# Optimization experiments

Measured on AMD Instinct MI355X. Metric: run time of the kernel, lower is better.

## Reference

```python
"""One inference step of a conditioned hybrid decoder trunk (retention + GLA parallel head groups, SwiGLU FFN).

Each layer:
  mod = silu(c) @ w_ada + b_ada -> (shift1, scale1, gate1, shift2, scale2, gate2), one set per sequence
  h   = RMSNorm(x) * (1 + scale1) + shift1
  one combined input projection h @ w_in, columns split into
      retention group: q, k (4 heads x 128), v, output gate (4 heads x 128)
      GLA group      : q, k (4 heads x 64),  v, output gate (4 heads x 128), low-rank gate input (16)
  retention: rotary on q/k, fixed per-head decay gamma_h = 1 - 2^(-5-h), chunkwise-recurrent form
  GLA: per-token per-channel decay alpha_t = exp(logsigmoid(W2 W1 h + b) / 16), chunked form
  per-head RMSNorm, swish output gate, concat of both groups, one output projection
  x = x + gate1 * mix;  x = x + gate2 * SwiGLU(RMSNorm(x) * (1 + scale2) + shift2)
final RMSNorm.

Inputs:
  x_prompt  (BATCH, SEQ, D_MODEL), positions 0..SEQ-1, starting from zero state
  x_sample  (DEC_BATCH, DEC_SEQ, D_MODEL), positions PAST_LEN..PAST_LEN+DEC_SEQ-1
  state_ret (DEPTH, DEC_BATCH, RET_HEADS, RET_QK_DIM, RET_V_DIM)  retention state after PAST_LEN tokens
  state_gla (DEPTH, DEC_BATCH, GLA_HEADS, GLA_QK_DIM, GLA_V_DIM)  GLA state after PAST_LEN tokens
  c_prompt (BATCH, D_MODEL), c_sample (DEC_BATCH, D_MODEL)
  weights stacked with a leading DEPTH axis.
Returns the tuple:
  (y_prompt          (BATCH, SEQ, D_MODEL),
   y_sample          (DEC_BATCH, DEC_SEQ, D_MODEL),
   state_ret_prompt  (DEPTH, BATCH, RET_HEADS, RET_QK_DIM, RET_V_DIM),
   state_gla_prompt  (DEPTH, BATCH, GLA_HEADS, GLA_QK_DIM, GLA_V_DIM),
   state_ret_sample  (DEPTH, DEC_BATCH, RET_HEADS, RET_QK_DIM, RET_V_DIM),
   state_gla_sample  (DEPTH, DEC_BATCH, GLA_HEADS, GLA_QK_DIM, GLA_V_DIM))
"""
import jax, jax.numpy as jnp
from jax import lax
import numpy as np

D_MODEL = 1024
BATCH = 8
SEQ = 2048
DEPTH = 1
DEC_BATCH = 128
DEC_SEQ = 8
PAST_LEN = 16384

RET_HEADS = 4
RET_QK_DIM = 128
RET_V_DIM = D_MODEL // 2 // RET_HEADS
RET_WIDTH = RET_HEADS * RET_V_DIM
GLA_HEADS = 4
GLA_V_DIM = D_MODEL // 2 // GLA_HEADS
GLA_QK_DIM = GLA_V_DIM // 2
GLA_WIDTH = GLA_HEADS * GLA_V_DIM
GLA_GATE_RANK = 16
GLA_GATE_NORMALIZER = 16.0
MIX_WIDTH = RET_WIDTH + GLA_WIDTH
D_FF = -(-8 * D_MODEL // (3 * 256)) * 256
IN_SPLITS = (RET_HEADS * RET_QK_DIM, RET_HEADS * RET_QK_DIM, RET_WIDTH, RET_WIDTH,
             GLA_HEADS * GLA_QK_DIM, GLA_HEADS * GLA_QK_DIM, GLA_WIDTH, GLA_WIDTH, GLA_GATE_RANK)
IN_DIM = sum(IN_SPLITS)
RET_CHUNK = 128
GLA_CHUNK = 64
ROPE_BASE = 10000.0
EPS = 1e-6


def rmsnorm(x, gain):
    xf = x.astype(jnp.float32)
    y = xf * lax.rsqrt(jnp.mean(xf * xf, axis=-1, keepdims=True) + EPS)
    return (y * gain.astype(jnp.float32)).astype(x.dtype)


def rotary(x, pos):
    half = x.shape[-1] // 2
    inv = ROPE_BASE ** (-jnp.arange(half, dtype=jnp.float32) / half)
    ang = pos.astype(jnp.float32)[:, None] * inv[None, :]
    cos, sin = jnp.cos(ang), jnp.sin(ang)
    x1, x2 = x[..., :half], x[..., half:]
    return jnp.concatenate([x1 * cos - x2 * sin, x1 * sin + x2 * cos], axis=-1)


def to_chunks(a, chunk):
    B, H, L, d = a.shape
    return a.reshape(B, H, L // chunk, chunk, d).transpose(2, 0, 1, 3, 4)


def from_chunks(a):
    N, B, H, C, d = a.shape
    return a.transpose(1, 2, 0, 3, 4).reshape(B, H, N * C, d)


def retention_chunked(q, k, v, s0, log_gamma, chunk):
    """S_t = gamma S_{t-1} + k_t^T v_t, o_t = q_t S_t (exact chunkwise form).
    q,k: (B,H,L,dk) v: (B,H,L,dv) s0: (B,H,dk,dv) log_gamma: (H,)"""
    idx = jnp.arange(chunk, dtype=jnp.float32)
    lg = log_gamma[:, None]
    diff = idx[:, None] - idx[None, :]
    causal = diff >= 0
    decay_mat = jnp.where(causal[None], jnp.exp(lg[:, :, None] * jnp.where(causal, diff, 0.0)[None]), 0.0)
    q_dec = jnp.exp(lg * (idx + 1.0))[None, :, :, None]
    k_dec = jnp.exp(lg * (chunk - 1.0 - idx))[None, :, :, None]
    g_chunk = jnp.exp(log_gamma * chunk)[None, :, None, None]

    def step(s, inp):
        qi, ki, vi = inp
        att = jnp.einsum('bhid,bhjd->bhij', qi, ki) * decay_mat[None]
        o = jnp.einsum('bhij,bhjv->bhiv', att, vi) + jnp.einsum('bhid,bhdv->bhiv', qi * q_dec, s)
        s = s * g_chunk + jnp.einsum('bhjd,bhjv->bhdv', ki * k_dec, vi)
        return s, o

    s, o = lax.scan(step, s0, (to_chunks(q, chunk), to_chunks(k, chunk), to_chunks(v, chunk)))
    return from_chunks(o), s


def gla_chunked(q, k, v, g, s0, chunk):
    """S_t = diag(exp(g_t)) S_{t-1} + k_t^T v_t, o_t = q_t S_t (exact chunked form).
    q,k,g: (B,H,L,dk) with g <= 0, v: (B,H,L,dv), s0: (B,H,dk,dv)"""
    causal = jnp.tril(jnp.ones((chunk, chunk), dtype=bool))[None, None, :, :, None]

    def step(s, inp):
        qi, ki, vi, gi = inp
        b = jnp.cumsum(gi, axis=2)
        rel = jnp.where(causal, b[:, :, :, None, :] - b[:, :, None, :, :], -jnp.inf)
        att = jnp.einsum('bhid,bhjd,bhijd->bhij', qi, ki, jnp.exp(rel))
        o = jnp.einsum('bhij,bhjv->bhiv', att, vi) + jnp.einsum('bhid,bhdv->bhiv', qi * jnp.exp(b), s)
        b_last = b[:, :, -1:, :]
        s = s * jnp.exp(b_last[:, :, 0, :])[..., None] + jnp.einsum('bhjd,bhjv->bhdv', ki * jnp.exp(b_last - b), vi)
        return s, o

    s, o = lax.scan(step, s0, (to_chunks(q, chunk), to_chunks(k, chunk), to_chunks(v, chunk), to_chunks(g, chunk)))
    return from_chunks(o), s


def split_heads(a, n_heads):
    B, L, W = a.shape
    return a.reshape(B, L, n_heads, W // n_heads).transpose(0, 2, 1, 3).astype(jnp.float32)


def head_norm(o, gain):
    B, H, L, d = o.shape
    o = o.transpose(0, 2, 1, 3)
    o = o * lax.rsqrt(jnp.mean(o * o, axis=-1, keepdims=True) + EPS)
    return (o * gain.reshape(H, d).astype(jnp.float32)).reshape(B, L, H * d)


def hybrid_layer(x, c, s_ret, s_gla, pos, ret_chunk, gla_chunk,
                 w_ada, b_ada, mix_norm, w_in, w_gk_up, b_gk_up, ret_norm, gla_norm,
                 w_out, ffn_norm, w_gate_up, w_down):
    dt = x.dtype
    mod = jax.nn.silu(c) @ w_ada + b_ada
    sh1, sc1, gt1, sh2, sc2, gt2 = jnp.split(mod[:, None, :], 6, axis=-1)

    h = rmsnorm(x, mix_norm) * (1.0 + sc1) + sh1
    proj = h @ w_in
    cuts = [int(v) for v in np.cumsum(IN_SPLITS)[:-1]]
    q_r, k_r, v_r, g_r, q_g, k_g, v_g, g_g, lr = jnp.split(proj, cuts, axis=-1)

    q_r = rotary(split_heads(q_r, RET_HEADS), pos)
    k_r = rotary(split_heads(k_r, RET_HEADS), pos) * (RET_QK_DIM ** -0.5)
    log_gamma = jnp.log1p(-jnp.exp2(-5.0 - jnp.arange(RET_HEADS, dtype=jnp.float32)))
    o_r, s_ret_new = retention_chunked(q_r, k_r, split_heads(v_r, RET_HEADS),
                                       s_ret.astype(jnp.float32), log_gamma, ret_chunk)
    o_r = head_norm(o_r, ret_norm) * jax.nn.silu(g_r.astype(jnp.float32))

    gk = jax.nn.log_sigmoid((lr @ w_gk_up + b_gk_up).astype(jnp.float32)) / GLA_GATE_NORMALIZER
    q_g = split_heads(q_g, GLA_HEADS) * (GLA_QK_DIM ** -0.5)
    o_g, s_gla_new = gla_chunked(q_g, split_heads(k_g, GLA_HEADS), split_heads(v_g, GLA_HEADS),
                                 split_heads(gk, GLA_HEADS), s_gla.astype(jnp.float32), gla_chunk)
    o_g = head_norm(o_g, gla_norm) * jax.nn.silu(g_g.astype(jnp.float32))

    mix = jnp.concatenate([o_r, o_g], axis=-1).astype(dt) @ w_out
    x = x + gt1 * mix

    h2 = rmsnorm(x, ffn_norm) * (1.0 + sc2) + sh2
    a, b = jnp.split(h2 @ w_gate_up, 2, axis=-1)
    x = x + gt2 * ((jax.nn.silu(a) * b) @ w_down)
    return x, s_ret_new, s_gla_new


def setup_inputs(seed: int = 0) -> dict:
    key = jax.random.key(seed)
    ks = jax.random.split(key, 20)
    f32 = jnp.float32
    n = lambda k, shape, s: jax.random.normal(k, shape, f32) * s
    return {
        "x_prompt": n(ks[0], (BATCH, SEQ, D_MODEL), 1.0),
        "x_sample": n(ks[1], (DEC_BATCH, DEC_SEQ, D_MODEL), 1.0),
        "state_ret": n(ks[2], (DEPTH, DEC_BATCH, RET_HEADS, RET_QK_DIM, RET_V_DIM), 0.1),
        "state_gla": n(ks[3], (DEPTH, DEC_BATCH, GLA_HEADS, GLA_QK_DIM, GLA_V_DIM), 0.1),
        "c_prompt": n(ks[4], (BATCH, D_MODEL), 1.0),
        "c_sample": n(ks[5], (DEC_BATCH, D_MODEL), 1.0),
        "w_ada": n(ks[6], (DEPTH, D_MODEL, 6 * D_MODEL), 0.5 * D_MODEL ** -0.5),
        "b_ada": n(ks[7], (DEPTH, 6 * D_MODEL), 0.01),
        "mix_norm": 1.0 + n(ks[8], (DEPTH, D_MODEL), 0.02),
        "w_in": n(ks[9], (DEPTH, D_MODEL, IN_DIM), D_MODEL ** -0.5),
        "w_gk_up": n(ks[10], (DEPTH, GLA_GATE_RANK, GLA_HEADS * GLA_QK_DIM), GLA_GATE_RANK ** -0.5),
        "b_gk_up": n(ks[11], (DEPTH, GLA_HEADS * GLA_QK_DIM), 0.01),
        "ret_norm": 1.0 + n(ks[12], (DEPTH, RET_WIDTH), 0.02),
        "gla_norm": 1.0 + n(ks[13], (DEPTH, GLA_WIDTH), 0.02),
        "w_out": n(ks[14], (DEPTH, MIX_WIDTH, D_MODEL), MIX_WIDTH ** -0.5),
        "ffn_norm": 1.0 + n(ks[15], (DEPTH, D_MODEL), 0.02),
        "w_gate_up": n(ks[16], (DEPTH, D_MODEL, 2 * D_FF), D_MODEL ** -0.5),
        "w_down": n(ks[17], (DEPTH, D_FF, D_MODEL), D_FF ** -0.5),
        "final_norm": 1.0 + n(ks[18], (D_MODEL,), 0.02),
    }


def reference(x_prompt, x_sample, state_ret, state_gla, c_prompt, c_sample,
              w_ada, b_ada, mix_norm, w_in, w_gk_up, b_gk_up, ret_norm, gla_norm,
              w_out, ffn_norm, w_gate_up, w_down, final_norm):
    pos_prompt = jnp.arange(SEQ, dtype=jnp.int32)
    pos_sample = PAST_LEN + jnp.arange(DEC_SEQ, dtype=jnp.int32)
    L_p = x_prompt.shape[1]
    L_s = x_sample.shape[1]
    ret_chunk_p = min(RET_CHUNK, L_p)
    gla_chunk_p = min(GLA_CHUNK, L_p)
    zero_ret = jnp.zeros((x_prompt.shape[0], RET_HEADS, RET_QK_DIM, RET_V_DIM), jnp.float32)
    zero_gla = jnp.zeros((x_prompt.shape[0], GLA_HEADS, GLA_QK_DIM, GLA_V_DIM), jnp.float32)

    hp, hs = x_prompt, x_sample
    ret_p, gla_p, ret_s, gla_s = [], [], [], []
    for l in range(DEPTH):
        params = (w_ada[l], b_ada[l], mix_norm[l], w_in[l], w_gk_up[l], b_gk_up[l], ret_norm[l],
                  gla_norm[l], w_out[l], ffn_norm[l], w_gate_up[l], w_down[l])
        hp, sr, sg = hybrid_layer(hp, c_prompt, zero_ret, zero_gla, pos_prompt,
                                  ret_chunk_p, gla_chunk_p, *params)
        ret_p.append(sr)
        gla_p.append(sg)
        hs, sr, sg = hybrid_layer(hs, c_sample, state_ret[l], state_gla[l], pos_sample,
                                  L_s, L_s, *params)
        ret_s.append(sr)
        gla_s.append(sg)

    y_prompt = rmsnorm(hp, final_norm)
    y_sample = rmsnorm(hs, final_norm)
    state_ret_prompt = jnp.stack(ret_p)
    state_gla_prompt = jnp.stack(gla_p)
    state_ret_sample = jnp.stack(ret_s)
    state_gla_sample = jnp.stack(gla_s)
    return (y_prompt, y_sample, state_ret_prompt, state_gla_prompt, state_ret_sample, state_gla_sample)
```

## Files before the change

### kernel.hip

```cpp
#include <hip/hip_runtime.h>
#include <hip/hip_cooperative_groups.h>
#include <cstdio>
#include <cstdint>
namespace cg = cooperative_groups;

constexpr int NTOKP = 16384, NTOK = 17408, DM = 1024, NPROJ = 3840, DFF = 2816, MODW = 6144;
__device__ __forceinline__ int row_seq(int row) { return row < NTOKP ? (row >> 11) : 8 + ((row - NTOKP) >> 3); }
__device__ __forceinline__ int row_rope(int row) { return row < NTOKP ? (row & 2047) : 2048 + ((row - NTOKP) & 7); }
namespace pg8 {
#define PG8_LAS __attribute__((address_space(3)))
typedef unsigned short bf16_t;
typedef short bf16x8 __attribute__((ext_vector_type(8)));
typedef float f32x4 __attribute__((ext_vector_type(4)));
typedef unsigned u32x4 __attribute__((ext_vector_type(4)));
constexpr int BM = 256, BK = 64, HALF = 128, HTB = HALF * BK * 2  , STAGE_BYTES = 8 * HTB, NXCD = 8, WGM = 8;

__host__ __device__ __forceinline__ int lds_byte(int r, int c) { const int st = (r >> 4) * 2 + (c >> 5), rr = r & 15, cc = c & 31, ob = rr * 64 + cc * 2; return st * 1024 + (ob ^ (((ob >> 9) & 1) << 5)); }
__host__ __device__ __forceinline__ void stage_rc(int b, int& R, int& C) { const int st = b / 1024, sb = b % 1024, swz = sb ^ (((sb >> 9) & 1) << 5); R = (st >> 1) * 16 + swz / 64; C = (st & 1) * 32 + (swz % 64) / 2; }
__host__ __device__ __forceinline__ int perm32(int rho) { const int n = rho >> 4, i = rho & 15; return 8 * (i >> 2) + 4 * n + (i & 3); }

struct Unit { int pm, pn, k0, nt; };
struct Gemm { const bf16_t* A; const bf16_t* Bt; int M, N, K; };

struct StaticOrder {
// ... 264 lines not shown
        const v4u a = *(const v4u*)(g + (size_t)(2 * jp) * gp + v8 * 8), b = *(const v4u*)(g + (size_t)(2 * jp + 1) * gp + v8 * 8);
#pragma unroll
        for (int e = 0; e < 4; ++e) {
            *(LAS unsigned*)(l + (v8 * 8 + 2 * e) * ls + 2 * jp) = (a[e] & 0xffffu) | (b[e] << 16);
            *(LAS unsigned*)(l + (v8 * 8 + 2 * e + 1) * ls + 2 * jp) = (a[e] >> 16) | (b[e] & 0xffff0000u);
        }
    }
}

struct Frame {
    const float *x_p, *x_s, *st_ret, *st_gla, *c_p, *c_s, *w_ada, *b_ada, *mix_norm, *w_in, *w_gk, *b_gk, *ret_norm, *gla_norm, *w_out, *ffn_norm, *w_gu, *w_dn, *fin_norm;
    float* out; unsigned char* ws;
    bf16 *WIN, *WOUT, *WGU, *WDN, *H, *MIX, *PROJ, *HID, *SRET, *SGLA; float *MOD, *RC, *RS, *UR, *UG, *BL;
};

__device__ __forceinline__ void p0_transpose_item(const float* W, int ldw, bf16* WT, int K, int kind, int item, LAS float* scr) {
    const int t = threadIdx.x, nkt = K / 256, nt = item / nkt, kt = item % nkt, r0 = nt * 64;
    int src0 = r0, valid = 64;
    if (kind == 0) { if (r0 < 1024) { const int pn = r0 >> 8, within = r0 & 255, bj = within >> 7, hl = (within & 127) >> 6; src0 = pn * 256 + hl * 128 + bj * 64; }
                     else { valid = 3600 - r0; valid = valid < 0 ? 0 : (valid > 64 ? 64 : valid); } }
    else if (kind == 1) { const int pn = r0 >> 8, within = r0 & 255, bj = within >> 7, idx = within & 127; src0 = bj * DFF + pn * 128 + idx; }
    const int c4 = (t & 15) * 4;
    f32x4 v[8];
#pragma unroll
    for (int i = 0; i < 8; ++i) { const int kk = (t >> 4) + 32 * i; v[i] = (f32x4){0.f, 0.f, 0.f, 0.f};
        if (c4 < valid) v[i] = __builtin_nontemporal_load((const f32x4*)(W + (size_t)(kt * 256 + kk) * ldw + src0 + c4)); }
#pragma unroll
    for (int i = 0; i < 8; ++i) { const int kk = (t >> 4) + 32 * i;
        scr[(c4 + 0) * 264 + kk] = v[i][0]; scr[(c4 + 1) * 264 + kk] = v[i][1]; scr[(c4 + 2) * 264 + kk] = v[i][2]; scr[(c4 + 3) * 264 + kk] = v[i][3]; }
    __syncthreads();
#pragma unroll
    for (int i = 0; i < 4; ++i) { const int c = t + NTHR * i, n = c >> 5, k8 = (c & 31) * 8;
        const f32x4 a = *(const LAS f32x4*)(scr + n * 264 + k8), b = *(const LAS f32x4*)(scr + n * 264 + k8 + 4);
        v4u w; w.x = pk2(a[0], a[1]); w.y = pk2(a[2], a[3]); w.z = pk2(b[0], b[1]); w.w = pk2(b[2], b[3]);
        *(v4u*)(WT + (size_t)(r0 + n) * K + kt * 256 + k8) = w; }
    __syncthreads();
}
__device__ __forceinline__ void p0_mod_slab(const Frame& F, int slab, LAS float* red) {
    const int t = threadIdx.x, lane = t & 63, w = __builtin_amdgcn_readfirstlane(t >> 6), l15 = lane & 15, quad = lane >> 4;
    f32x4 acc[9][2];
#pragma unroll
    for (int rt = 0; rt < 9; ++rt) { acc[rt][0] = (f32x4){0.f, 0.f, 0.f, 0.f}; acc[rt][1] = acc[rt][0]; }
#pragma unroll 1
    for (int ks = 0; ks < 4; ++ks) {
        const int k0 = w * 128 + ks * 32 + quad * 8;
        bf16x8 bfr[2];
#pragma unroll
        for (int ct = 0; ct < 2; ++ct) { const float* wp = F.w_ada + (size_t)k0 * MODW + slab * 32 + ct * 16 + l15; v4u p;
            p.x = pk2(__builtin_nontemporal_load(wp), __builtin_nontemporal_load(wp + MODW)); p.y = pk2(__builtin_nontemporal_load(wp + 2 * MODW), __builtin_nontemporal_load(wp + 3 * MODW));
            p.z = pk2(__builtin_nontemporal_load(wp + 4 * MODW), __builtin_nontemporal_load(wp + 5 * MODW)); p.w = pk2(__builtin_nontemporal_load(wp + 6 * MODW), __builtin_nontemporal_load(wp + 7 * MODW));
            bfr[ct] = __builtin_bit_cast(bf16x8, p); }
// ... 14 lines not shown
        __syncthreads();
    }
    for (int i = t; i < 18 * 256; i += NTHR) { const int tile = i >> 8, ln = (i >> 2) & 63, r = i & 3, rt = tile >> 1, ct = tile & 1;
        const int row = rt * 16 + (ln >> 4) * 4 + r, col = slab * 32 + ct * 16 + (ln & 15);
        if (row < 136) F.MOD[(size_t)row * MODW + col] = red[i] + F.b_ada[col]; }
    __syncthreads();
}
__device__ __forceinline__ void p0_prologue(const Frame& F, LAS unsigned char* lds) {
    const int G = gridDim.x, bx = blockIdx.x;
    LAS float* scr = (LAS float*)lds;
    for (int idx = bx * NTHR + threadIdx.x; idx < ROPE_ROWS * 64; idx += G * NTHR) { const int p = idx >> 6, j = idx & 63; const int pos = p < 2048 ? p : 16384 + (p - 2048);
        const float inv = (float)exp2(-(double)j * (13.287712379549449 / 64.0)); const float ang = (float)pos * inv;
        double rev = (double)ang * 0.15915494309189535; rev -= __builtin_rint(rev); const float fr = (float)rev;
        F.RC[idx] = __builtin_amdgcn_cosf(fr); F.RS[idx] = __builtin_amdgcn_sinf(fr); }
    for (int s = bx; s < 192; s += G) p0_mod_slab(F, s, scr);
    constexpr int N_IN = 60 * 4, N_OUT = 16 * 4, N_GU = 88 * 4, N_DN = 16 * 11;
    for (int it = (bx + G - (192 % G)) % G; it < N_IN + N_OUT + N_GU + N_DN; it += G) {
        if (it < N_IN) p0_transpose_item(F.w_in, 3600, F.WIN, DM, 0, it, scr);
        else if (it < N_IN + N_OUT) p0_transpose_item(F.w_out, DM, F.WOUT, DM, 2, it - N_IN, scr);
        else if (it < N_IN + N_OUT + N_GU) p0_transpose_item(F.w_gu, 2 * DFF, F.WGU, DM, 1, it - N_IN - N_OUT, scr);
        else p0_transpose_item(F.w_dn, DM, F.WDN, DFF, 2, it - N_IN - N_OUT - N_GU, scr);
    }
}
template <bool MODULATE> __device__ __forceinline__ void norm_phase(const float* xp, const float* xs, const float* gain, const float* mod, int shi, int sci, bf16* H, float* Y,
                                                                    const float* parts, int nparts, const float* gate) {
    const int lane = threadIdx.x & 63, gw = blockIdx.x * 8 + (threadIdx.x >> 6), nw = gridDim.x * 8;
    f32x4 g[4];
#pragma unroll
    for (int i = 0; i < 4; ++i) g[i] = *(const f32x4*)(gain + 4 * lane + 256 * i);
    for (int row = gw; row < NTOK; row += nw) {
        const float* x = row < NTOKP ? xp + (size_t)row * DM : xs + (size_t)(row - NTOKP) * DM;
        f32x4 v[4];
#pragma unroll
        for (int i = 0; i < 4; ++i) v[i] = *(const f32x4*)(x + 4 * lane + 256 * i);
        if (nparts > 0 && row >= NTOKP) {
            const float* gp = gate + (size_t)row_seq(row) * MODW; const float* pp = parts + (size_t)(row - NTOKP) * DM;
#pragma unroll
// ... 138 lines not shown
            for (int n0 = 0; n0 < 32; n0 += 4) { f32x4 u[4][2], bl[4][2];
#pragma unroll
                for (int k = 0; k < 4; ++k) { u[k][0] = *(const f32x4*)(U + (size_t)(n0 + k) * 8192); u[k][1] = *(const f32x4*)(U + (size_t)(n0 + k) * 8192 + 4);
                    bl[k][0] = *(const f32x4*)(BLp + (n0 + k) * 64); bl[k][1] = *(const f32x4*)(BLp + (n0 + k) * 64 + 4); }
#pragma unroll
                for (int k = 0; k < 4; ++k) { v4u o; o.x = pk2(S[0], S[1]); o.y = pk2(S[2], S[3]); o.z = pk2(S[4], S[5]); o.w = pk2(S[6], S[7]);
                    *(v4u*)(Sp + (size_t)(n0 + k) * 8192) = o;
#pragma unroll
                    for (int e = 0; e < 8; ++e) S[e] = __expf(bl[k][e >> 2][e & 3]) * S[e] + u[k][e >> 2][e & 3]; } }
            float* so = F.out + O_SGP + (size_t)bh * 8192;
#pragma unroll
            for (int e = 0; e < 8; ++e) so[(d8 + e) * 128 + v] = S[e];
        }
    }
}
template <int DK, bool GLA> __device__ __forceinline__ void sample_item(const Frame& F, int bs, int h, LAS unsigned char* lds) {
    const int t = threadIdx.x, lane = t & 63, w = t >> 6;
    LAS float* qs = (LAS float*)lds;
    LAS float* ks = qs + 8 * DK;
    LAS float* dc = ks + 8 * DK;
    LAS float* vs = dc + 8 * DK;
    LAS float* part = vs + 8 * 128;
    LAS float* lrs = part + 4 * 8 * 128;
    constexpr int DPT = DK / 4;
    const int v = t & 127, dq = t >> 7, d0 = dq * DPT;
    const float* S0 = (GLA ? F.st_gla : F.st_ret) + (size_t)(bs * 4 + h) * DK * 128;
    float* So = F.out + (GLA ? O_SGS : O_SRS) + (size_t)(bs * 4 + h) * DK * 128;
    float S[DPT];
#pragma unroll
    for (int i = 0; i < DPT; ++i) S[i] = __builtin_nontemporal_load(S0 + (d0 + i) * 128 + v);
    const size_t row0 = (size_t)NTOKP + bs * 8;
    const int qcol = GLA ? C_QG + h * 64 : C_QR + h * 128, kcol = GLA ? C_KG + h * 64 : C_KR + h * 128;
    const int vcol = GLA ? C_VG + h * 128 : C_VR + h * 128, gcol = GLA ? C_GG + h * 128 : C_GR + h * 128;
    for (int idx = t; idx < 8 * DK; idx += NTHR) { const int tok = idx / DK, d = idx % DK;
        qs[idx] = bf2f(F.PROJ[(row0 + tok) * NPROJ + qcol + d]); ks[idx] = bf2f(F.PROJ[(row0 + tok) * NPROJ + kcol + d]); }
    for (int idx = t; idx < 8 * 128; idx += NTHR) { const int tok = idx >> 7, v = idx & 127; vs[idx] = bf2f(F.PROJ[(row0 + tok) * NPROJ + vcol + v]); }
    if (GLA) { if (t < 128) lrs[t] = bf2f(F.PROJ[(row0 + (t >> 4)) * NPROJ + C_LR + (t & 15)]); }
    __syncthreads();
    if (GLA) { const int tok = t >> 6, d = t & 63; float z = F.b_gk[h * 64 + d];
#pragma unroll
        for (int r = 0; r < 16; ++r) z += lrs[tok * 16 + r] * F.w_gk[r * 256 + h * 64 + d];
        dc[t] = __expf(logsig16(z));
        __syncthreads(); }
    const float gam = 1.0f - exp2f(-5.0f - (float)h);
#pragma unroll
    for (int tok = 0; tok < 8; ++tok) { const float vv = vs[tok * 128 + v]; float po = 0.f;
#pragma unroll
        for (int i4 = 0; i4 < DPT; i4 += 4) {
            const f32x4 kk = *(const LAS f32x4*)(ks + tok * DK + d0 + i4), qq = *(const LAS f32x4*)(qs + tok * DK + d0 + i4);
            f32x4 dd = (f32x4){gam, gam, gam, gam}; if (GLA) dd = *(const LAS f32x4*)(dc + tok * DK + d0 + i4);
#pragma unroll
            for (int e = 0; e < 4; ++e) { S[i4 + e] = dd[e] * S[i4 + e] + kk[e] * vv; po += qq[e] * S[i4 + e]; } }
        part[(dq * 8 + tok) * 128 + v] = po; }
#pragma unroll
    for (int i = 0; i < DPT; ++i) __builtin_nontemporal_store(S[i], So + (d0 + i) * 128 + v);
    __syncthreads();
    { const int tok = w; const size_t row = row0 + tok; const float* gain = (GLA ? F.gla_norm : F.ret_norm) + h * 128;
      float o[2];
#pragma unroll
      for (int q = 0; q < 2; ++q) { const int vv = lane + 64 * q; o[q] = part[(0 * 8 + tok) * 128 + vv] + part[(1 * 8 + tok) * 128 + vv] + part[(2 * 8 + tok) * 128 + vv] + part[(3 * 8 + tok) * 128 + vv]; }
      const float ss = wave_sum(o[0] * o[0] + o[1] * o[1]);
      const float rstd = rsqrtf(ss * (1.0f / 128.0f) + 1e-6f);
#pragma unroll
      for (int q = 0; q < 2; ++q) { const int vv = lane + 64 * q; const float g = bf2f(F.PROJ[row * NPROJ + gcol + vv]);
          F.MIX[row * DM + (GLA ? 512 : 0) + h * 128 + vv] = f2bf(o[q] * rstd * gain[vv] * silu_f(g)); } }
    __syncthreads();
}
__device__ __forceinline__ void ret_pass2(const Frame& F, int item, LAS unsigned char* lds) {
    const int b = item >> 6, h = (item >> 4) & 3, n = item & 15;
    const int t = threadIdx.x, lane = t & 63, w = __builtin_amdgcn_readfirstlane(t >> 6), l15 = lane & 15, quad = lane >> 4;
    LAS bf16* Qs = (LAS bf16*)lds; LAS bf16* Ks = Qs + 128 * 136; LAS bf16* Vt = Ks + 128 * 136; LAS bf16* St = Vt + 128 * 136;
    const size_t row0 = (size_t)b * 2048 + n * 128;
    tile_g2l<128, 16>(F.PROJ + row0 * NPROJ + C_QR + h * 128, NPROJ, Qs, 136);
    tile_g2l<128, 16>(F.PROJ + row0 * NPROJ + C_KR + h * 128, NPROJ, Ks, 136);
    tile_g2l<128, 16>(F.SRET + (size_t)((b * 4 + h) * 16 + n) * 16384, 128, St, 136);
    tile_g2l<128, 16>(F.PROJ + row0 * NPROJ + C_VR + h * 128, NPROJ, Vt, 136);
    __syncthreads();
    const float lg2 = log1pf(-exp2f(-5.0f - (float)h)) * 1.4426950408889634f;
    const int i0 = 16 * w;
    bf16x8 qa[4];
#pragma unroll
    for (int ks = 0; ks < 4; ++ks) qa[ks] = frag(Qs, i0 + l15, ks * 32 + quad * 8, 136);
    f32x4 acc[8];
#pragma unroll
    for (int vt = 0; vt < 8; ++vt) { acc[vt] = (f32x4){0.f, 0.f, 0.f, 0.f};
#pragma unroll
        for (int ks = 0; ks < 4; ++ks) acc[vt] = MFMA16(qa[ks], frag(St, 16 * vt + l15, ks * 32 + quad * 8, 136), acc[vt]); }
// ... 13 lines not shown
#pragma unroll
        for (int r = 0; r < 4; ++r) { const int diff = (i0 + quad * 4 + r) - (16 * jt + l15);
            const float val = diff >= 0 ? sv[r] * __builtin_amdgcn_exp2f(lg2 * (float)diff) : 0.f;
            At[(quad * 4 + r) * 136 + 16 * jt + l15] = f2bf(val); }
    }
    asm volatile("s_waitcnt lgkmcnt(0)" ::: "memory");
    const int nks = (w >> 1) + 1;
    for (int ks = 0; ks < nks; ++ks) { const bf16x8 aa = frag(At, l15, ks * 32 + quad * 8, 136);
#pragma unroll
        for (int vt = 0; vt < 8; ++vt) acc[vt] = MFMA16(aa, frag_tr(Vt, ks * 32, 16 * vt, 136, lane), acc[vt]); }
    f32x4 ss = (f32x4){0.f, 0.f, 0.f, 0.f};
#pragma unroll
    for (int vt = 0; vt < 8; ++vt) ss += acc[vt] * acc[vt];
#pragma unroll
    for (int r = 0; r < 4; ++r) { float v = ss[r]; v += __shfl_xor(v, 1); v += __shfl_xor(v, 2); v += __shfl_xor(v, 4); v += __shfl_xor(v, 8); ss[r] = rsqrtf(v * (1.0f / 128.0f) + 1e-6f); }
#pragma unroll
    for (int vt = 0; vt < 8; ++vt) { const int col = h * 128 + 16 * vt + l15; const float gn = F.ret_norm[col];
#pragma unroll
        for (int r = 0; r < 4; ++r) { const size_t row = row0 + i0 + quad * 4 + r; const float g = bf2f(F.PROJ[row * NPROJ + C_GR + col]);
            F.MIX[row * DM + col] = f2bf(acc[vt][r] * ss[r] * gn * silu_f(g)); } }
    __syncthreads();
}
__device__ __forceinline__ void gla_pass2(const Frame& F, int item, LAS unsigned char* lds) {
    const int b = item >> 7, h = (item >> 5) & 3, n = item & 31;
    const int t = threadIdx.x, lane = t & 63, w = __builtin_amdgcn_readfirstlane(t >> 6), l15 = lane & 15, quad = lane >> 4;
    LAS bf16* Qs = (LAS bf16*)lds;
    LAS bf16* Ks = Qs + 64 * 72;
    LAS bf16* Vt = Ks + 64 * 72;
    LAS bf16* St = Vt + 64 * 136;
    LAS bf16* Aw = St + 128 * 72;
    LAS float* bcum = (LAS float*)(lds + 73728);
    LAS float* lrs = bcum + 4096;
    LAS float* tot = lrs + 1024;
    LAS float* ssx = tot + 512;
    const size_t row0 = (size_t)b * 2048 + n * 64;
    tile_g2l<64, 16>(F.PROJ + row0 * NPROJ + C_VG + h * 128, NPROJ, Vt, 136);
    tile_g2l<128, 8>(F.SGLA + (size_t)((b * 4 + h) * 32 + n) * 8192, 64, St, 72);
    gla_gk_cumsum(F, h, row0, bcum, lrs, tot);
    { const int i = t >> 3, d8 = (t & 7) * 8;
      const v4u q = *(const v4u*)(F.PROJ + (row0 + i) * NPROJ + C_QG + h * 64 + d8), k = *(const v4u*)(F.PROJ + (row0 + i) * NPROJ + C_KG + h * 64 + d8);
      const f32x4 b0 = *(const LAS f32x4*)(bcum + i * 64 + d8), b1 = *(const LAS f32x4*)(bcum + i * 64 + d8 + 4);
      v4u qo, ko;
#pragma unroll
      for (int e = 0; e < 4; ++e) { const float ba = e < 2 ? b0[2 * e] : b1[2 * e - 4], bb = e < 2 ? b0[2 * e + 1] : b1[2 * e - 3];
          const float ea = __expf(ba), eb = __expf(bb);
          qo[e] = pk2(bf2f(q[e] & 0xffffu) * ea, bf2f(q[e] >> 16) * eb);
          ko[e] = pk2(bf2f(k[e] & 0xffffu) * __builtin_amdgcn_rcpf(ea), bf2f(k[e] >> 16) * __builtin_amdgcn_rcpf(eb)); }
      *(LAS v4u*)(Qs + i * 72 + d8) = qo; *(LAS v4u*)(Ks + i * 72 + d8) = ko; }
    __syncthreads();
    const int rt = w & 3, vh = w >> 2, i0 = 16 * rt;
// ... 18 lines not shown
    }
    asm volatile("s_waitcnt lgkmcnt(0)" ::: "memory");
    const int nks = (rt >> 1) + 1;
    for (int ks = 0; ks < nks; ++ks) { const bf16x8 aa = frag(At, l15, ks * 32 + quad * 8, 72);
#pragma unroll
        for (int v4 = 0; v4 < 4; ++v4) acc[v4] = MFMA16(aa, frag_tr(Vt, ks * 32, 16 * (vh * 4 + v4), 136, lane), acc[v4]); }
    f32x4 ss = (f32x4){0.f, 0.f, 0.f, 0.f};
#pragma unroll
    for (int v4 = 0; v4 < 4; ++v4) ss += acc[v4] * acc[v4];
#pragma unroll
    for (int r = 0; r < 4; ++r) { float v = ss[r]; v += __shfl_xor(v, 1); v += __shfl_xor(v, 2); v += __shfl_xor(v, 4); v += __shfl_xor(v, 8); ss[r] = v; }
    if (l15 == 0) { ssx[w * 16 + quad * 4 + 0] = ss[0]; ssx[w * 16 + quad * 4 + 1] = ss[1]; ssx[w * 16 + quad * 4 + 2] = ss[2]; ssx[w * 16 + quad * 4 + 3] = ss[3]; }
    __syncthreads();
#pragma unroll
    for (int r = 0; r < 4; ++r) ss[r] = rsqrtf((ssx[w * 16 + quad * 4 + r] + ssx[(w ^ 4) * 16 + quad * 4 + r]) * (1.0f / 128.0f) + 1e-6f);
#pragma unroll
    for (int v4 = 0; v4 < 4; ++v4) { const int hv = h * 128 + 16 * (vh * 4 + v4) + l15; const float gn = F.gla_norm[hv];
#pragma unroll
        for (int r = 0; r < 4; ++r) { const size_t row = row0 + i0 + quad * 4 + r; const float g = bf2f(F.PROJ[row * NPROJ + C_GG + hv]);
            F.MIX[row * DM + 512 + hv] = f2bf(acc[v4][r] * ss[r] * gn * silu_f(g)); } }
    __syncthreads();
}
#define XB_TMO      128
#define XB_XCNT(j)  (256  + 64 * (j))
#define XB_XSUB(j)  (1280 + 64 * (j))
#define XB_XGEN(j)  (2304 + 64 * (j))
#define XB_TOP      3328
#define XB_TOPGEN   3392
#define XCD_BAR_WORDS 3456
#define XB_SPIN_CAP (1u << 18)

__device__ __forceinline__ unsigned xb_ld(unsigned* p)              { return __hip_atomic_load(p, __ATOMIC_RELAXED, __HIP_MEMORY_SCOPE_AGENT); }
__device__ __forceinline__ unsigned xb_add(unsigned* p, unsigned v) { return __hip_atomic_fetch_add(p, v, __ATOMIC_RELAXED, __HIP_MEMORY_SCOPE_AGENT); }
__device__ __forceinline__ unsigned xb_xcc_id() { return (unsigned)__builtin_amdgcn_s_getreg((3 << 11) | 20) & 0xFu; }
#define XB_SPIN(cond, bar) do { unsigned _sp = 0; while (cond) { __builtin_amdgcn_s_sleep(1); \
// ... 75 lines not shown
    F.w_dn = a.in[17]; F.fin_norm = a.in[18]; F.out = a.out; F.ws = a.ws;
    F.WIN = (bf16*)(a.ws + WS_WIN); F.WOUT = (bf16*)(a.ws + WS_WOUT); F.WGU = (bf16*)(a.ws + WS_WGU); F.WDN = (bf16*)(a.ws + WS_WDN);
    F.H = (bf16*)(a.ws + WS_H); F.MIX = (bf16*)(a.ws + WS_MIX); F.PROJ = (bf16*)(a.ws + WS_PROJ); F.HID = (bf16*)(a.ws + WS_HID);
    F.SRET = (bf16*)(a.ws + WS_SRET); F.SGLA = (bf16*)(a.ws + WS_SGLA);
    F.UR = a.out; F.UG = a.out + (size_t)512 * 16384; F.BL = (float*)(a.ws + WS_BL);
    F.MOD = (float*)(a.ws + WS_MOD); F.RC = (float*)(a.ws + WS_ROPE); F.RS = F.RC + ROPE_ROWS * 64;
    const int G = gridDim.x, bx = blockIdx.x, lo = a.ph_lo, hi = a.ph_hi;
#define IN(k) (lo <= (k) && (k) < hi)
#define SEAM(k) do { if (IN(k) && IN((k) + 1)) xcd_barrier(bar); } while (0)
#define RUN(k, BODY) do { if (IN(k)) { for (int rep = 0; rep < ((PROBE_PH == (k)) ? PROBE_REPS : 1); ++rep) { if (rep) xcd_barrier(bar); BODY; } } SEAM(k); } while (0)
#define PH0 p0_prologue(F, lds)
#define PH1 norm_phase<true>(F.x_p, F.x_s, F.mix_norm, F.MOD, 0, 1, F.H, nullptr, nullptr, 0, nullptr)
#define PH2 { pg8::Gemm g{F.H, F.WIN, NTOK, NPROJ, DM}; pg8::StaticOrder S; S.init(NTOK, NPROJ, G, bx, DM); pg8::EpiProj E{F.PROJ, F.RC, F.RS}; \
        pg8::gemm_phase<pg8::EpiProj, pg8::StaticOrder, true, true>(lds, g, S, E); }
#define PH3 { for (int it = bx; it < 1536; it += G) { if (it < 512) ret_u_item(F, it, lds); else gla_u_item(F, it - 512, lds); } \
        for (int j = bx; j < 1024; j += G) { if (j < 512) sample_item<128, false>(F, j >> 2, j & 3, lds); else sample_item<64, true>(F, (j - 512) >> 2, j & 3, lds); } }
#define PHSCAN scan_phase(F)
#define PH4 { for (int it = bx; it < 1536; it += G) { if (it < 512) ret_pass2(F, it, lds); else gla_pass2(F, it - 512, lds); } }
#define PH5 { pg8::Gemm g{F.MIX, F.WOUT, NTOK, DM, DM}; pg8::TailSplitOrder S; S.init(G, bx, DM, 8); pg8::EpiRes E{F.x_p, F.x_s, F.out, F.MOD + 2 * DM, (float*)(a.ws + WS_PART1)}; \
        pg8::gemm_phase<pg8::EpiRes, pg8::TailSplitOrder, true, true>(lds, g, S, E); }
#define PH6 norm_phase<true>(F.out, F.x_s, F.ffn_norm, F.MOD, 3, 4, F.H, F.out, (const float*)(a.ws + WS_PART1), 8, F.MOD + 2 * DM)
#define PH7 { pg8::Gemm g{F.H, F.WGU, NTOK, 2 * DFF, DM}; pg8::StaticOrder S; S.init(NTOK, 2 * DFF, G, bx, DM); pg8::EpiSwiGLU E{F.HID}; \
        pg8::gemm_phase<pg8::EpiSwiGLU, pg8::StaticOrder, true, true>(lds, g, S, E); }
#define PH8 { pg8::Gemm g{F.HID, F.WDN, NTOK, DM, DFF}; pg8::TailSplitOrder S; S.init(G, bx, DFF, 11); pg8::EpiRes E{F.out, F.out + (size_t)NTOKP * DM, F.out, F.MOD + 5 * DM, (float*)(a.ws + WS_PART2)}; \
        pg8::gemm_phase<pg8::EpiRes, pg8::TailSplitOrder, true, true>(lds, g, S, E); }
#define PH9 norm_phase<false>(F.out, F.out + (size_t)NTOKP * DM, F.fin_norm, nullptr, 0, 0, nullptr, F.out, (const float*)(a.ws + WS_PART2), 11, F.MOD + 5 * DM)
    RUN(0, PH0); RUN(1, PH1);
#ifdef PROBE_SYNCS
    for (int i = 0; i < PROBE_SYNCS; ++i) xcd_barrier(bar);
#endif
    RUN(2, PH2); RUN(3, PH3); RUN(4, PHSCAN); RUN(5, PH4); RUN(6, PH5); RUN(7, PH6); RUN(8, PH7); RUN(9, PH8); RUN(10, PH9);
}

extern "C" void kernel_launch(void* const* d_in, const int* in_sizes, int n_in, void* d_out, int out_size, void* d_ws, size_t ws_size, hipStream_t stream) {
    static int grid = 0;
    if (grid == 0) {
        int dev = 0, cus = 0, per_cu = 0;
        if (n_in != 19 || ws_size < WS_END) { fprintf(stderr, "kernel_launch: unexpected n_in %d / ws %zu\n", n_in, ws_size); grid = -1; return; }
        (void)hipGetDevice(&dev);
        (void)hipDeviceGetAttribute(&cus, hipDeviceAttributeMultiprocessorCount, dev);
        (void)hipFuncSetAttribute((const void*)hybrid_fwd, hipFuncAttributeMaxDynamicSharedMemorySize, LDS_BYTES);
        (void)hipOccupancyMaxActiveBlocksPerMultiprocessor(&per_cu, (const void*)hybrid_fwd, NTHR, LDS_BYTES);
        if (per_cu < 1) { fprintf(stderr, "kernel_launch: occupancy query reports %d blocks per CU\n", per_cu); grid = -1; return; }
        grid = cus;
        if (grid > 256) grid = 256;
    }
// ... 15 lines not shown
```

Measured before the change: 820.8 us.

## Pipeline weight transposes, pair decode sample items, vectorize gated-norm epilogues

Weight transposes in the prologue become a software-pipelined loop that loads the next item's tile into registers while the current tile is packed and stored. The decode sample step now runs two head items per 512-thread block, each half with its own LDS region and twice as many state rows per thread. The retention and GLA pass-2 epilogues prefetch output-gate values as 16-byte vectors, stage the normalized outputs through LDS, and write MIX with vector stores instead of scalar bf16 stores. Probe macros for duplicating phases are also added but are off by default. The main costs targeted are exposed load latency and scattered narrow global accesses, paid for with higher register and LDS pressure.

```diff
diff --git a/kernel.hip b/kernel.hip
--- a/kernel.hip
+++ b/kernel.hip
@@ -302,27 +302,49 @@
     bf16 *WIN, *WOUT, *WGU, *WDN, *H, *MIX, *PROJ, *HID, *SRET, *SGLA; float *MOD, *RC, *RS, *UR, *UG, *BL;
 };
 
-__device__ __forceinline__ void p0_transpose_item(const float* W, int ldw, bf16* WT, int K, int kind, int item, LAS float* scr) {
-    const int t = threadIdx.x, nkt = K / 256, nt = item / nkt, kt = item % nkt, r0 = nt * 64;
+struct TrItem { const float* src; bf16* dst; int ldw, K, valid; };
+__device__ __forceinline__ TrItem tr_decode(const Frame& F, int it) {
+    constexpr int N_IN = 60 * 4, N_OUT = 16 * 4, N_GU = 88 * 4;
+    const float* W; bf16* WT; int ldw, K, kind, item;
+    if (it < N_IN) { W = F.w_in; ldw = 3600; WT = F.WIN; K = DM; kind = 0; item = it; }
+    else if (it < N_IN + N_OUT) { W = F.w_out; ldw = DM; WT = F.WOUT; K = DM; kind = 2; item = it - N_IN; }
+    else if (it < N_IN + N_OUT + N_GU) { W = F.w_gu; ldw = 2 * DFF; WT = F.WGU; K = DM; kind = 1; item = it - N_IN - N_OUT; }
+    else { W = F.w_dn; ldw = DM; WT = F.WDN; K = DFF; kind = 2; item = it - N_IN - N_OUT - N_GU; }
+    const int nkt = K / 256, nt = item / nkt, kt = item % nkt, r0 = nt * 64;
     int src0 = r0, valid = 64;
     if (kind == 0) { if (r0 < 1024) { const int pn = r0 >> 8, within = r0 & 255, bj = within >> 7, hl = (within & 127) >> 6; src0 = pn * 256 + hl * 128 + bj * 64; }
                      else { valid = 3600 - r0; valid = valid < 0 ? 0 : (valid > 64 ? 64 : valid); } }
     else if (kind == 1) { const int pn = r0 >> 8, within = r0 & 255, bj = within >> 7, idx = within & 127; src0 = bj * DFF + pn * 128 + idx; }
-    const int c4 = (t & 15) * 4;
+    TrItem d; d.src = W + (size_t)(kt * 256) * ldw + src0; d.dst = WT + (size_t)r0 * K + kt * 256; d.ldw = ldw; d.K = K; d.valid = valid; return d;
+}
+__device__ __forceinline__ void tr_load(const TrItem& d, f32x4 (&v)[8]) {
+    const int t = threadIdx.x, c4 = (t & 15) * 4;
+#pragma unroll
+    for (int i = 0; i < 8; ++i) { const int kk = (t >> 4) + 32 * i; v[i] = (f32x4){0.f, 0.f, 0.f, 0.f};
+        if (c4 < d.valid) v[i] = __builtin_nontemporal_load((const f32x4*)(d.src + (size_t)kk * d.ldw + c4)); }
+}
+__device__ __forceinline__ void p0_transposes(const Frame& F, int first, int step, LAS float* scr) {
+    constexpr int N_ALL = 60 * 4 + 16 * 4 + 88 * 4 + 16 * 11;
+    const int t = threadIdx.x, c4 = (t & 15) * 4;
     f32x4 v[8];
-#pragma unroll
-    for (int i = 0; i < 8; ++i) { const int kk = (t >> 4) + 32 * i; v[i] = (f32x4){0.f, 0.f, 0.f, 0.f};
-        if (c4 < valid) v[i] = __builtin_nontemporal_load((const f32x4*)(W + (size_t)(kt * 256 + kk) * ldw + src0 + c4)); }
-#pragma unroll
-    for (int i = 0; i < 8; ++i) { const int kk = (t >> 4) + 32 * i;
-        scr[(c4 + 0) * 264 + kk] = v[i][0]; scr[(c4 + 1) * 264 + kk] = v[i][1]; scr[(c4 + 2) * 264 + kk] = v[i][2]; scr[(c4 + 3) * 264 + kk] = v[i][3]; }
-    __syncthreads();
-#pragma unroll
-    for (int i = 0; i < 4; ++i) { const int c = t + NTHR * i, n = c >> 5, k8 = (c & 31) * 8;
-        const f32x4 a = *(const LAS f32x4*)(scr + n * 264 + k8), b = *(const LAS f32x4*)(scr + n * 264 + k8 + 4);
-        v4u w; w.x = pk2(a[0], a[1]); w.y = pk2(a[2], a[3]); w.z = pk2(b[0], b[1]); w.w = pk2(b[2], b[3]);
-        *(v4u*)(WT + (size_t)(r0 + n) * K + kt * 256 + k8) = w; }
-    __syncthreads();
+    int it = first;
+    if (it < N_ALL) { const TrItem d = tr_decode(F, it); tr_load(d, v); }
+    while (it < N_ALL) {
+        const TrItem d = tr_decode(F, it);
+#pragma unroll
+        for (int i = 0; i < 8; ++i) { const int kk = (t >> 4) + 32 * i;
+            scr[(c4 + 0) * 264 + kk] = v[i][0]; scr[(c4 + 1) * 264 + kk] = v[i][1]; scr[(c4 + 2) * 264 + kk] = v[i][2]; scr[(c4 + 3) * 264 + kk] = v[i][3]; }
+        __syncthreads();
+        const int nx = it + step;
+        if (nx < N_ALL) { const TrItem dn = tr_decode(F, nx); tr_load(dn, v); }
+#pragma unroll
+        for (int i = 0; i < 4; ++i) { const int c = t + NTHR * i, n = c >> 5, k8 = (c & 31) * 8;
+            const f32x4 a = *(const LAS f32x4*)(scr + n * 264 + k8), b = *(const LAS f32x4*)(scr + n * 264 + k8 + 4);
+            v4u w; w.x = pk2(a[0], a[1]); w.y = pk2(a[2], a[3]); w.z = pk2(b[0], b[1]); w.w = pk2(b[2], b[3]);
+            *(v4u*)(d.dst + (size_t)n * d.K + k8) = w; }
+        __syncthreads();
+        it = nx;
+    }
 }
 __device__ __forceinline__ void p0_mod_slab(const Frame& F, int slab, LAS float* red) {
     const int t = threadIdx.x, lane = t & 63, w = __builtin_amdgcn_readfirstlane(t >> 6), l15 = lane & 15, quad = lane >> 4;
@@ -367,13 +389,7 @@
         double rev = (double)ang * 0.15915494309189535; rev -= __builtin_rint(rev); const float fr = (float)rev;
         F.RC[idx] = __builtin_amdgcn_cosf(fr); F.RS[idx] = __builtin_amdgcn_sinf(fr); }
     for (int s = bx; s < 192; s += G) p0_mod_slab(F, s, scr);
-    constexpr int N_IN = 60 * 4, N_OUT = 16 * 4, N_GU = 88 * 4, N_DN = 16 * 11;
-    for (int it = (bx + G - (192 % G)) % G; it < N_IN + N_OUT + N_GU + N_DN; it += G) {
-        if (it < N_IN) p0_transpose_item(F.w_in, 3600, F.WIN, DM, 0, it, scr);
-        else if (it < N_IN + N_OUT) p0_transpose_item(F.w_out, DM, F.WOUT, DM, 2, it - N_IN, scr);
-        else if (it < N_IN + N_OUT + N_GU) p0_transpose_item(F.w_gu, 2 * DFF, F.WGU, DM, 1, it - N_IN - N_OUT, scr);
-        else p0_transpose_item(F.w_dn, DM, F.WDN, DFF, 2, it - N_IN - N_OUT - N_GU, scr);
-    }
+    p0_transposes(F, (bx + G - (192 % G)) % G, G, scr);
 }
 template <bool MODULATE> __device__ __forceinline__ void norm_phase(const float* xp, const float* xs, const float* gain, const float* mod, int shi, int sci, bf16* H, float* Y,
                                                                     const float* parts, int nparts, const float* gate) {
@@ -542,33 +558,36 @@
         }
     }
 }
-template <int DK, bool GLA> __device__ __forceinline__ void sample_item(const Frame& F, int bs, int h, LAS unsigned char* lds) {
-    const int t = threadIdx.x, lane = t & 63, w = t >> 6;
-    LAS float* qs = (LAS float*)lds;
+template <int DK, bool GLA> __device__ __forceinline__ void sample_pair(const Frame& F, int item0, LAS unsigned char* lds) {
+    const int tt = threadIdx.x, half = tt >> 8, t = tt & 255, lane = t & 63, w = t >> 6;
+    const int item = item0 + half, bs = item >> 2, h = item & 3;
+    LAS float* qs = (LAS float*)(lds + half * 32768);
     LAS float* ks = qs + 8 * DK;
     LAS float* dc = ks + 8 * DK;
     LAS float* vs = dc + 8 * DK;
     LAS float* part = vs + 8 * 128;
-    LAS float* lrs = part + 4 * 8 * 128;
-    constexpr int DPT = DK / 4;
+    LAS float* lrs = part + 2 * 8 * 128;
+    constexpr int DPT = DK / 2;
     const int v = t & 127, dq = t >> 7, d0 = dq * DPT;
     const float* S0 = (GLA ? F.st_gla : F.st_ret) + (size_t)(bs * 4 + h) * DK * 128;
-    float* So = F.out + (GLA ? O_SGS : O_SRS) + (size_t)(bs * 4 + h) * DK * 128;
     float S[DPT];
-#pragma unroll
-    for (int i = 0; i < DPT; ++i) S[i] = __builtin_nontemporal_load(S0 + (d0 + i) * 128 + v);
+    { const float* sp = S0 + d0 * 128 + v;
+#pragma unroll
+      for (int i = 0; i < DPT; ++i) S[i] = __builtin_nontemporal_load(sp + i * 128); }
     const size_t row0 = (size_t)NTOKP + bs * 8;
     const int qcol = GLA ? C_QG + h * 64 : C_QR + h * 128, kcol = GLA ? C_KG + h * 64 : C_KR + h * 128;
     const int vcol = GLA ? C_VG + h * 128 : C_VR + h * 128, gcol = GLA ? C_GG + h * 128 : C_GR + h * 128;
-    for (int idx = t; idx < 8 * DK; idx += NTHR) { const int tok = idx / DK, d = idx % DK;
+    for (int idx = t; idx < 8 * DK; idx += 256) { const int tok = idx / DK, d = idx % DK;
         qs[idx] = bf2f(F.PROJ[(row0 + tok) * NPROJ + qcol + d]); ks[idx] = bf2f(F.PROJ[(row0 + tok) * NPROJ + kcol + d]); }
-    for (int idx = t; idx < 8 * 128; idx += NTHR) { const int tok = idx >> 7, v = idx & 127; vs[idx] = bf2f(F.PROJ[(row0 + tok) * NPROJ + vcol + v]); }
+    for (int idx = t; idx < 8 * 128; idx += 256) { const int tok = idx >> 7, vv = idx & 127; vs[idx] = bf2f(F.PROJ[(row0 + tok) * NPROJ + vcol + vv]); }
     if (GLA) { if (t < 128) lrs[t] = bf2f(F.PROJ[(row0 + (t >> 4)) * NPROJ + C_LR + (t & 15)]); }
     __syncthreads();
-    if (GLA) { const int tok = t >> 6, d = t & 63; float z = F.b_gk[h * 64 + d];
-#pragma unroll
-        for (int r = 0; r < 16; ++r) z += lrs[tok * 16 + r] * F.w_gk[r * 256 + h * 64 + d];
-        dc[t] = __expf(logsig16(z));
+    if (GLA) {
+#pragma unroll
+        for (int k2 = 0; k2 < 2; ++k2) { const int e = t + 256 * k2, tok = e >> 6, d = e & 63; float z = F.b_gk[h * 64 + d];
+#pragma unroll
+            for (int r = 0; r < 16; ++r) z += lrs[tok * 16 + r] * F.w_gk[r * 256 + h * 64 + d];
+            dc[e] = __expf(logsig16(z)); }
         __syncthreads(); }
     const float gam = 1.0f - exp2f(-5.0f - (float)h);
 #pragma unroll
@@ -580,18 +599,26 @@
 #pragma unroll
             for (int e = 0; e < 4; ++e) { S[i4 + e] = dd[e] * S[i4 + e] + kk[e] * vv; po += qq[e] * S[i4 + e]; } }
         part[(dq * 8 + tok) * 128 + v] = po; }
-#pragma unroll
-    for (int i = 0; i < DPT; ++i) __builtin_nontemporal_store(S[i], So + (d0 + i) * 128 + v);
-    __syncthreads();
-    { const int tok = w; const size_t row = row0 + tok; const float* gain = (GLA ? F.gla_norm : F.ret_norm) + h * 128;
-      float o[2];
-#pragma unroll
-      for (int q = 0; q < 2; ++q) { const int vv = lane + 64 * q; o[q] = part[(0 * 8 + tok) * 128 + vv] + part[(1 * 8 + tok) * 128 + vv] + part[(2 * 8 + tok) * 128 + vv] + part[(3 * 8 + tok) * 128 + vv]; }
-      const float ss = wave_sum(o[0] * o[0] + o[1] * o[1]);
-      const float rstd = rsqrtf(ss * (1.0f / 128.0f) + 1e-6f);
-#pragma unroll
-      for (int q = 0; q < 2; ++q) { const int vv = lane + 64 * q; const float g = bf2f(F.PROJ[row * NPROJ + gcol + vv]);
-          F.MIX[row * DM + (GLA ? 512 : 0) + h * 128 + vv] = f2bf(o[q] * rstd * gain[vv] * silu_f(g)); } }
+    { float* So = F.out + (GLA ? O_SGS : O_SRS) + (size_t)(bs * 4 + h) * DK * 128 + d0 * 128 + v;
+#pragma unroll
+      for (int i = 0; i < DPT; ++i) __builtin_nontemporal_store(S[i], So + i * 128); }
+    float gpre[2][2];
+#pragma unroll
+    for (int k2 = 0; k2 < 2; ++k2)
+#pragma unroll
+        for (int q = 0; q < 2; ++q) gpre[k2][q] = bf2f(F.PROJ[(row0 + 2 * w + k2) * NPROJ + gcol + lane + 64 * q]);
+    __syncthreads();
+    { const float* gain = (GLA ? F.gla_norm : F.ret_norm) + h * 128;
+#pragma unroll
+      for (int k2 = 0; k2 < 2; ++k2) { const int tok = 2 * w + k2; const size_t row = row0 + tok;
+          float o[2];
+#pragma unroll
+          for (int q = 0; q < 2; ++q) { const int vv = lane + 64 * q; o[q] = part[(0 * 8 + tok) * 128 + vv] + part[(1 * 8 + tok) * 128 + vv]; }
+          const float ss = wave_sum(o[0] * o[0] + o[1] * o[1]);
+          const float rstd = rsqrtf(ss * (1.0f / 128.0f) + 1e-6f);
+#pragma unroll
+          for (int q = 0; q < 2; ++q) { const int vv = lane + 64 * q;
+              F.MIX[row * DM + (GLA ? 512 : 0) + h * 128 + vv] = f2bf(o[q] * rstd * gain[vv] * silu_f(gpre[k2][q])); } } }
     __syncthreads();
 }
 __device__ __forceinline__ void ret_pass2(const Frame& F, int item, LAS unsigned char* lds) {
@@ -599,6 +626,9 @@
     const int t = threadIdx.x, lane = t & 63, w = __builtin_amdgcn_readfirstlane(t >> 6), l15 = lane & 15, quad = lane >> 4;
     LAS bf16* Qs = (LAS bf16*)lds; LAS bf16* Ks = Qs + 128 * 136; LAS bf16* Vt = Ks + 128 * 136; LAS bf16* St = Vt + 128 * 136;
     const size_t row0 = (size_t)b * 2048 + n * 128;
+    v4u gt[4];
+#pragma unroll
+    for (int i = 0; i < 4; ++i) gt[i] = *(const v4u*)(F.PROJ + (row0 + 16 * (t >> 6) + (lane >> 4) + 4 * i) * NPROJ + C_GR + h * 128 + (lane & 15) * 8);
     tile_g2l<128, 16>(F.PROJ + row0 * NPROJ + C_QR + h * 128, NPROJ, Qs, 136);
     tile_g2l<128, 16>(F.PROJ + row0 * NPROJ + C_KR + h * 128, NPROJ, Ks, 136);
     tile_g2l<128, 16>(F.SRET + (size_t)((b * 4 + h) * 16 + n) * 16384, 128, St, 136);
@@ -642,11 +672,21 @@
     for (int vt = 0; vt < 8; ++vt) ss += acc[vt] * acc[vt];
 #pragma unroll
     for (int r = 0; r < 4; ++r) { float v = ss[r]; v += __shfl_xor(v, 1); v += __shfl_xor(v, 2); v += __shfl_xor(v, 4); v += __shfl_xor(v, 8); ss[r] = rsqrtf(v * (1.0f / 128.0f) + 1e-6f); }
-#pragma unroll
-    for (int vt = 0; vt < 8; ++vt) { const int col = h * 128 + 16 * vt + l15; const float gn = F.ret_norm[col];
-#pragma unroll
-        for (int r = 0; r < 4; ++r) { const size_t row = row0 + i0 + quad * 4 + r; const float g = bf2f(F.PROJ[row * NPROJ + C_GR + col]);
-            F.MIX[row * DM + col] = f2bf(acc[vt][r] * ss[r] * gn * silu_f(g)); } }
+    __syncthreads();
+    { LAS float* Ow = (LAS float*)(lds + 34816) + w * (16 * 132);
+#pragma unroll
+      for (int vt = 0; vt < 8; ++vt)
+#pragma unroll
+          for (int r = 0; r < 4; ++r) Ow[(quad * 4 + r) * 132 + 16 * vt + l15] = acc[vt][r] * ss[r];
+      asm volatile("s_waitcnt lgkmcnt(0)" ::: "memory");
+      const int c8 = (lane & 15) * 8;
+      const f32x4 gn0 = *(const f32x4*)(F.ret_norm + h * 128 + c8), gn1 = *(const f32x4*)(F.ret_norm + h * 128 + c8 + 4);
+#pragma unroll
+      for (int i = 0; i < 4; ++i) { const int rr = (lane >> 4) + 4 * i;
+          const f32x4 a = *(const LAS f32x4*)(Ow + rr * 132 + c8) * gn0, bq = *(const LAS f32x4*)(Ow + rr * 132 + c8 + 4) * gn1;
+          v4u o; o.x = pk2(a[0] * silu_f(bf2f(gt[i].x & 0xffffu)), a[1] * silu_f(bf2f(gt[i].x >> 16))); o.y = pk2(a[2] * silu_f(bf2f(gt[i].y & 0xffffu)), a[3] * silu_f(bf2f(gt[i].y >> 16)));
+          o.z = pk2(bq[0] * silu_f(bf2f(gt[i].z & 0xffffu)), bq[1] * silu_f(bf2f(gt[i].z >> 16))); o.w = pk2(bq[2] * silu_f(bf2f(gt[i].w & 0xffffu)), bq[3] * silu_f(bf2f(gt[i].w >> 16)));
+          *(v4u*)(F.MIX + (row0 + i0 + rr) * DM + h * 128 + c8) = o; } }
     __syncthreads();
 }
 __device__ __forceinline__ void gla_pass2(const Frame& F, int item, LAS unsigned char* lds) {
@@ -662,6 +702,9 @@
     LAS float* tot = lrs + 1024;
     LAS float* ssx = tot + 512;
     const size_t row0 = (size_t)b * 2048 + n * 64;
+    v4u gt[2];
+#pragma unroll
+    for (int i = 0; i < 2; ++i) gt[i] = *(const v4u*)(F.PROJ + (row0 + 16 * ((t >> 6) & 3) + (lane >> 3) + 8 * i) * NPROJ + C_GG + h * 128 + (t >> 8) * 64 + (lane & 7) * 8);
     tile_g2l<64, 16>(F.PROJ + row0 * NPROJ + C_VG + h * 128, NPROJ, Vt, 136);
     tile_g2l<128, 8>(F.SGLA + (size_t)((b * 4 + h) * 32 + n) * 8192, 64, St, 72);
     gla_gk_cumsum(F, h, row0, bcum, lrs, tot);
@@ -710,11 +753,20 @@
     __syncthreads();
 #pragma unroll
     for (int r = 0; r < 4; ++r) ss[r] = rsqrtf((ssx[w * 16 + quad * 4 + r] + ssx[(w ^ 4) * 16 + quad * 4 + r]) * (1.0f / 128.0f) + 1e-6f);
-#pragma unroll
-    for (int v4 = 0; v4 < 4; ++v4) { const int hv = h * 128 + 16 * (vh * 4 + v4) + l15; const float gn = F.gla_norm[hv];
-#pragma unroll
-        for (int r = 0; r < 4; ++r) { const size_t row = row0 + i0 + quad * 4 + r; const float g = bf2f(F.PROJ[row * NPROJ + C_GG + hv]);
-            F.MIX[row * DM + 512 + hv] = f2bf(acc[v4][r] * ss[r] * gn * silu_f(g)); } }
+    { LAS float* Ow = (LAS float*)lds + w * (16 * 68);
+#pragma unroll
+      for (int v4 = 0; v4 < 4; ++v4)
+#pragma unroll
+          for (int r = 0; r < 4; ++r) Ow[(quad * 4 + r) * 68 + 16 * v4 + l15] = acc[v4][r] * ss[r];
+      asm volatile("s_waitcnt lgkmcnt(0)" ::: "memory");
+      const int c8 = (lane & 7) * 8, hv = h * 128 + vh * 64 + c8;
+      const f32x4 gn0 = *(const f32x4*)(F.gla_norm + hv), gn1 = *(const f32x4*)(F.gla_norm + hv + 4);
+#pragma unroll
+      for (int i = 0; i < 2; ++i) { const int rr = (lane >> 3) + 8 * i;
+          const f32x4 a = *(const LAS f32x4*)(Ow + rr * 68 + c8) * gn0, bq = *(const LAS f32x4*)(Ow + rr * 68 + c8 + 4) * gn1;
+          v4u o; o.x = pk2(a[0] * silu_f(bf2f(gt[i].x & 0xffffu)), a[1] * silu_f(bf2f(gt[i].x >> 16))); o.y = pk2(a[2] * silu_f(bf2f(gt[i].y & 0xffffu)), a[3] * silu_f(bf2f(gt[i].y >> 16)));
+          o.z = pk2(bq[0] * silu_f(bf2f(gt[i].z & 0xffffu)), bq[1] * silu_f(bf2f(gt[i].z >> 16))); o.w = pk2(bq[2] * silu_f(bf2f(gt[i].w & 0xffffu)), bq[3] * silu_f(bf2f(gt[i].w >> 16)));
+          *(v4u*)(F.MIX + (row0 + i0 + rr) * DM + 512 + hv) = o; } }
     __syncthreads();
 }
 #define XB_TMO      128
@@ -820,7 +872,7 @@
 #define PH2 { pg8::Gemm g{F.H, F.WIN, NTOK, NPROJ, DM}; pg8::StaticOrder S; S.init(NTOK, NPROJ, G, bx, DM); pg8::EpiProj E{F.PROJ, F.RC, F.RS}; \
         pg8::gemm_phase<pg8::EpiProj, pg8::StaticOrder, true, true>(lds, g, S, E); }
 #define PH3 { for (int it = bx; it < 1536; it += G) { if (it < 512) ret_u_item(F, it, lds); else gla_u_item(F, it - 512, lds); } \
-        for (int j = bx; j < 1024; j += G) { if (j < 512) sample_item<128, false>(F, j >> 2, j & 3, lds); else sample_item<64, true>(F, (j - 512) >> 2, j & 3, lds); } }
+        for (int j = bx; j < 512; j += G) { if (j < 256) sample_pair<128, false>(F, 2 * j, lds); else sample_pair<64, true>(F, 2 * (j - 256), lds); } }
 #define PHSCAN scan_phase(F)
 #define PH4 { for (int it = bx; it < 1536; it += G) { if (it < 512) ret_pass2(F, it, lds); else gla_pass2(F, it - 512, lds); } }
 #define PH5 { pg8::Gemm g{F.MIX, F.WOUT, NTOK, DM, DM}; pg8::TailSplitOrder S; S.init(G, bx, DM, 8); pg8::EpiRes E{F.x_p, F.x_s, F.out, F.MOD + 2 * DM, (float*)(a.ws + WS_PART1)}; \
@@ -830,12 +882,26 @@
         pg8::gemm_phase<pg8::EpiSwiGLU, pg8::StaticOrder, true, true>(lds, g, S, E); }
 #define PH8 { pg8::Gemm g{F.HID, F.WDN, NTOK, DM, DFF}; pg8::TailSplitOrder S; S.init(G, bx, DFF, 11); pg8::EpiRes E{F.out, F.out + (size_t)NTOKP * DM, F.out, F.MOD + 5 * DM, (float*)(a.ws + WS_PART2)}; \
         pg8::gemm_phase<pg8::EpiRes, pg8::TailSplitOrder, true, true>(lds, g, S, E); }
+#define PH8D { pg8::Gemm g{F.HID, F.WDN, NTOK, DM, DFF}; pg8::TailSplitOrder S; S.init(G, bx, DFF, 11); pg8::EpiRes E{F.out, F.out + (size_t)NTOKP * DM, (float*)(a.ws + WS_H), F.MOD + 5 * DM, (float*)(a.ws + WS_PART2)}; \
+        pg8::gemm_phase<pg8::EpiRes, pg8::TailSplitOrder, true, true>(lds, g, S, E); }
 #define PH9 norm_phase<false>(F.out, F.out + (size_t)NTOKP * DM, F.fin_norm, nullptr, 0, 0, nullptr, F.out, (const float*)(a.ws + WS_PART2), 11, F.MOD + 5 * DM)
     RUN(0, PH0); RUN(1, PH1);
 #ifdef PROBE_SYNCS
     for (int i = 0; i < PROBE_SYNCS; ++i) xcd_barrier(bar);
 #endif
-    RUN(2, PH2); RUN(3, PH3); RUN(4, PHSCAN); RUN(5, PH4); RUN(6, PH5); RUN(7, PH6); RUN(8, PH7); RUN(9, PH8); RUN(10, PH9);
+    RUN(2, PH2);
+#ifdef PROBE_DUP2
+    RUN(2, PH2);
+#endif
+#if defined(PROBE_DUP9)
+    RUN(3, PH3); RUN(4, PHSCAN); RUN(5, PH4); RUN(6, PH5); RUN(7, PH6); RUN(8, PH7); RUN(9, PH8D); RUN(9, PH8); RUN(10, PH9);
+#elif defined(PROBE_DUP6)
+    RUN(3, PH3); RUN(4, PHSCAN); RUN(5, PH4); RUN(6, PH5); RUN(6, PH5); RUN(7, PH6); RUN(8, PH7); RUN(9, PH8); RUN(10, PH9);
+#elif defined(PROBE_DUP8)
+    RUN(3, PH3); RUN(4, PHSCAN); RUN(5, PH4); RUN(6, PH5); RUN(7, PH6); RUN(8, PH7); RUN(8, PH7); RUN(9, PH8); RUN(10, PH9);
+#else
+    RUN(3, PH3); RUN(4, PHSCAN); RUN(5, PH4); RUN(6, PH5); RUN(7, PH6); RUN(8, PH7); RUN(9, PH8); RUN(10, PH9);
+#endif
 }
 
 extern "C" void kernel_launch(void* const* d_in, const int* in_sizes, int n_in, void* d_out, int out_size, void* d_ws, size_t ws_size, hipStream_t stream) {
```

After: 802.7 us. 2.2% less time.
